# Optimization experiments

Hardware: AMD Instinct MI355X
Metric: run time of the kernel (lower is better)

The kernel has to match this reference:

```python
import jax, jax.numpy as jnp
from jax import lax
import numpy as np

D_MODEL = 1024
BATCH = 16
SEQ = 256
DEPTH = 2
DEC_BATCH = 2
DEC_SEQ = 2048

GRID_W = 64
EXPAND = 2
D_INNER = EXPAND * D_MODEL
D_A = D_INNER // 2
DK_A = 128
H_A = D_A // DK_A
DV_A = D_A // H_A
D_B = D_INNER // 2
HS_B = 64
H_B = D_B // HS_B
R_DECAY = 64
R_ICL = 64
D_C = D_INNER
H_C = 4
DH_C = D_C // H_C
CHUNK_A = 32
CHUNK_C = 64
N_EVEN = (DEPTH + 1) // 2
N_ODD = DEPTH // 2
SHIFT_W_B = 3 * D_B + 2 * R_DECAY + 2 * R_ICL
IN_EVEN = 5 * D_A + SHIFT_W_B + D_B
IN_ODD = 5 * D_C + 4 * H_C
EPS = 1e-6
GN_EPS_B = 64e-5
F32 = jnp.float32


def _split(x, sizes):
    return jnp.split(x, np.cumsum(sizes)[:-1].tolist(), axis=-1)


def _rms_norm(x, g):
    xf = x.astype(F32)
    y = xf * lax.rsqrt(jnp.mean(xf * xf, axis=-1, keepdims=True) + EPS)
    return (y * g.astype(F32)).astype(x.dtype)


def _head_rms(y, g):
    b, t = y.shape[:2]
    y = y * lax.rsqrt(jnp.mean(y * y, axis=-1, keepdims=True) + EPS)
    return y.reshape(b, t, -1) * g.astype(F32)


def _head_group_norm(y, g, bias):
    b, t = y.shape[:2]
    yc = y - jnp.mean(y, axis=-1, keepdims=True)
    yn = yc * lax.rsqrt(jnp.mean(yc * yc, axis=-1, keepdims=True) + GN_EPS_B)
    return yn.reshape(b, t, -1) * g.astype(F32) + bias.astype(F32)


def _ada(cond, w, b):
    m = jax.nn.silu(cond) @ w + b
    shift, scale, gate = jnp.split(m, 3, axis=-1)
    return shift[:, None], scale[:, None], gate[:, None]


def _centred_shift(p, mu):
    prev = jnp.pad(p[:, :-1], ((0, 0), (1, 0), (0, 0)))
    nxt = jnp.pad(p[:, 1:], ((0, 0), (0, 1), (0, 0)))
    return p + mu[0] * (prev - p) + mu[1] * (nxt - p)


def _flip(a):
    return jnp.flip(a, axis=1)


def _to_chunks(a, L):
    b, t = a.shape[:2]
    a = a.reshape((b, t // L, L) + a.shape[2:])
    return jnp.moveaxis(jnp.moveaxis(a, 1, 0), 2, 3)


def _from_chunks(a):
    a = jnp.moveaxis(jnp.moveaxis(a, 3, 2), 0, 1)
    return a.reshape((a.shape[0], a.shape[1] * a.shape[2]) + a.shape[3:])


def _hgrn2_chunked(q, k, v, log_f, s0):
    L = CHUNK_A
    causal = jnp.tril(jnp.ones((L, L), dtype=bool))[:, :, None]

    def step(S, blk):
        qc, kc, vc, gc = blk
        b = jnp.cumsum(gc, axis=2)
        o = jnp.einsum("bhtd,bhde->bhte", qc * jnp.exp(b), S)
        rel = jnp.where(causal, b[:, :, :, None, :] - b[:, :, None, :, :], -jnp.inf)
        att = jnp.einsum("bhtd,bhsd,bhtsd->bhts", qc, kc, jnp.exp(rel))
        o = o + jnp.einsum("bhts,bhse->bhte", att, vc)
        b_end = b[:, :, -1:, :]
        S = jnp.exp(b_end[:, :, 0, :, None]) * S + jnp.einsum("bhsd,bhse->bhde", kc * jnp.exp(b_end - b), vc)
        return S, o

    S, o = lax.scan(step, s0, tuple(_to_chunks(a, L) for a in (q, k, v, log_f)))
    return _from_chunks(o), S


def _rwkv7_scan(r, log_w, k, v, kk, a, s0):
    def step(S, inp):
        rt, lwt, kt, vt, kkt, at = inp
        sa = jnp.einsum("bhvk,bhk->bhv", S, kkt)
        S = (S * jnp.exp(lwt)[:, :, None, :] - sa[..., None] * (kkt * at)[:, :, None, :]
             + vt[..., None] * kt[:, :, None, :])
        return S, jnp.einsum("bhvk,bhk->bhv", S, rt)

    S, y = lax.scan(step, s0, tuple(jnp.moveaxis(t, 1, 0) for t in (r, log_w, k, v, kk, a)))
    return jnp.moveaxis(y, 0, 1), S


def _mlstm_chunked(q, k, v, log_i, log_f, C0, n0, m0):
    L = CHUNK_C
    causal = jnp.tril(jnp.ones((L, L), dtype=bool))

    def step(carry, blk):
        C, n, m = carry
        qc, kc, vc, ic, fc = blk
        b = jnp.cumsum(fc, axis=-1)
        log_d = jnp.where(causal, b[..., :, None] - b[..., None, :] + ic[..., None, :], -jnp.inf)
        log_prev = b + m[..., None]
        m_t = jnp.maximum(log_prev, jnp.max(log_d, axis=-1))
        w_prev = jnp.exp(log_prev - m_t)
        s = jnp.einsum("bhtd,bhsd->bhts", qc, kc) * jnp.exp(log_d - m_t[..., None])
        num = w_prev[..., None] * jnp.einsum("bhtd,bhde->bhte", qc, C) + jnp.einsum("bhts,bhse->bhte", s, vc)
        den = w_prev * jnp.einsum("bhtd,bhd->bht", qc, n) + jnp.sum(s, axis=-1)
        h = num / jnp.maximum(jnp.abs(den), jnp.exp(-m_t))[..., None]
        log_s = b[..., -1:] - b + ic
        m_new = jnp.maximum(b[..., -1] + m, jnp.max(log_s, axis=-1))
        w_s = jnp.exp(log_s - m_new[..., None])
        w_old = jnp.exp(b[..., -1] + m - m_new)
        C = w_old[..., None, None] * C + jnp.einsum("bhs,bhsd,bhse->bhde", w_s, kc, vc)
        n = w_old[..., None] * n + jnp.einsum("bhs,bhsd->bhd", w_s, kc)
        return (C, n, m_new), h

    (C, n, m), h = lax.scan(step, (C0, n0, m0), tuple(_to_chunks(a, L) for a in (q, k, v, log_i, log_f)))
    return _from_chunks(h), C, n, m


def _short_conv(x, w, b, rows):
    bsz, t, ch = x.shape
    w = w.astype(x.dtype)
    if rows is None:
        y = lax.conv_general_dilated(x, w[1][:, None, :], (1,), "SAME",
                                     dimension_numbers=("NWC", "WIO", "NWC"), feature_group_count=ch)
    else:
        y = lax.conv_general_dilated(x.reshape(bsz, rows, GRID_W, ch), w[:, :, None, :], (1, 1), "SAME",
                                     dimension_numbers=("NHWC", "HWIO", "NHWC"),
                                     feature_group_count=ch).reshape(bsz, t, ch)
    return y + b.astype(x.dtype)


def _hgrn_rwkv_mixer(h, w_in, w_out, lb, hg_g, mu, w0, w2, a0, a2, k_k, k_a, r_k, gn_g, gn_b, s_hgrn, s_rwkv):
    bsz, t, _ = h.shape
    q_a, i_a, ff_a, fb_a, z_a, sh_in, z_b = _split(h @ w_in, [D_A] * 5 + [SHIFT_W_B, D_B])
    heads = lambda a, nh: a.astype(F32).reshape(bsz, t, nh, -1)
    lb = lb.astype(F32)
    q = heads(q_a, H_A)
    v_a = heads(i_a, H_A)

    def hgrn_gate(f_pre):
        f = lb + (1.0 - lb) * jax.nn.sigmoid(f_pre.astype(F32))
        return heads(jnp.log(f), H_A), heads(1.0 - f, H_A)

    lf_f, k_f = hgrn_gate(ff_a)
    lf_b, k_b = hgrn_gate(fb_a)
    s_hgrn = s_hgrn.astype(F32)
    o_f, sa_f = _hgrn2_chunked(q, k_f, v_a, lf_f, s_hgrn[:, 0])
    o_b, sa_b = _hgrn2_chunked(_flip(q), _flip(k_b), _flip(v_a), _flip(lf_b), s_hgrn[:, 1])
    out_a = _head_rms(o_f + _flip(o_b), hg_g) * jax.nn.silu(z_a.astype(F32))
    sh = _centred_shift(sh_in.astype(F32), mu.astype(F32))
    r, k, v, wl_f, wl_b, al_f, al_b = _split(sh, [D_B] * 3 + [R_DECAY] * 2 + [R_ICL] * 2)
    kk = heads(k * k_k, H_B)
    kk = kk / jnp.maximum(jnp.sqrt(jnp.sum(kk * kk, axis=-1, keepdims=True)), 1e-12)
    r_h = heads(r, H_B)
    v_h = heads(v, H_B)
    s_rwkv = s_rwkv.astype(F32)

    def rwkv_dir(wl, al, d, rev):
        u = w0[d] + jnp.tanh(wl) @ w2[d]
        log_w = heads(-jnp.exp(-jax.nn.softplus(-u) - 0.5), H_B)
        a = jax.nn.sigmoid(a0[d] + al @ a2[d])
        kd = k * (1.0 + (a - 1.0) * k_a)
        a, kd = heads(a, H_B), heads(kd, H_B)
        bonus = jnp.sum(r_h * kd * r_k, axis=-1, keepdims=True) * v_h
        seq = (r_h, log_w, kd, v_h, kk, a)
        if rev:
            seq = tuple(_flip(x) for x in seq)
        y, s = _rwkv7_scan(*seq, s_rwkv[:, d])
        return (_flip(y) if rev else y), bonus, s

    y_f, bo_f, sr_f = rwkv_dir(wl_f, al_f, 0, False)
    y_b, bo_b, sr_b = rwkv_dir(wl_b, al_b, 1, True)
    out_b = (_head_group_norm(y_f + y_b, gn_g, gn_b) + (bo_f + bo_b).reshape(bsz, t, -1)) * jax.nn.silu(z_b.astype(F32))
    out = jnp.concatenate([out_a, out_b], axis=-1).astype(h.dtype) @ w_out
    return out, jnp.stack([sa_f, sa_b], axis=1), jnp.stack([sr_f, sr_b], axis=1)


def _mlstm_mixer(h, w_in, w_out, conv_w, conv_b, gate_b, norm_g, s_c, s_n, s_m, rows):
    bsz, t, _ = h.shape
    qk, v, o, z, gates = _split(h @ w_in, [2 * D_C, D_C, D_C, D_C, 4 * H_C])
    qk = jax.nn.silu(_short_conv(qk, conv_w, conv_b, rows)).astype(F32)
    heads = lambda a: a.astype(F32).reshape(bsz, t, H_C, DH_C)
    q = heads(qk[..., :D_C])
    k = heads(qk[..., D_C:]) * (DH_C ** -0.5)
    v = heads(v)
    g = gates.astype(F32).reshape(bsz, t, 4, H_C) + gate_b.astype(F32)
    s_c, s_n, s_m = s_c.astype(F32), s_n.astype(F32), s_m.astype(F32)

    def run(d, rev):
        seq = (q, k, v, g[:, :, d], jax.nn.log_sigmoid(g[:, :, 2 + d]))
        if rev:
            seq = tuple(_flip(a) for a in seq)
        hd, C, n, m = _mlstm_chunked(*seq, s_c[:, d], s_n[:, d], s_m[:, d])
        return (_flip(hd) if rev else hd), C, n, m

    h_f, c_f, n_f, m_f = run(0, False)
    h_b, c_b, n_b, m_b = run(1, True)
    y = jax.nn.sigmoid(heads(o)) * (h_f + h_b)
    y = _head_rms(y, norm_g) * jax.nn.silu(z.astype(F32))
    return (y.astype(h.dtype) @ w_out, jnp.stack([c_f, c_b], axis=1),
            jnp.stack([n_f, n_b], axis=1), jnp.stack([m_f, m_b], axis=1))


def setup_inputs(seed: int = 0) -> dict:
    key = jax.random.key(seed)
    ks = iter(jax.random.split(key, 48))
    nrm = lambda shape, s: jax.random.normal(next(ks), shape, F32) * s
    inp = {}
    inp["x_prompt"] = nrm((BATCH, SEQ, D_MODEL), 1.0)
    inp["x_sample"] = nrm((DEC_BATCH, DEC_SEQ, D_MODEL), 1.0)
    inp["c"] = nrm((DEC_BATCH, D_MODEL), 1.0)
    inp["state_hgrn"] = nrm((DEC_BATCH, N_EVEN, 2, H_A, DK_A, DV_A), 0.3)
    inp["state_rwkv"] = nrm((DEC_BATCH, N_EVEN, 2, H_B, HS_B, HS_B), 0.1)
    inp["state_mlstm_C"] = nrm((DEC_BATCH, N_ODD, 2, H_C, DH_C, DH_C), 0.05)
    inp["state_mlstm_n"] = nrm((DEC_BATCH, N_ODD, 2, H_C, DH_C), 0.1)
# ... rest of the reference not shown
```

## Files before the change

### kernel.hip

```cpp
#include <hip/hip_runtime.h>
#include <cstdio>
#include <cstdint>

#define LAS __attribute__((address_space(3)))
#define GAS __attribute__((address_space(1)))
typedef unsigned short bf16_t;
typedef short bf16x8 __attribute__((ext_vector_type(8)));
typedef float f32x4 __attribute__((ext_vector_type(4)));
typedef float f32x2 __attribute__((ext_vector_type(2)));
typedef unsigned u32x4 __attribute__((ext_vector_type(4)));
typedef unsigned u32x2 __attribute__((ext_vector_type(2)));

namespace pg8 {
#define PG8_LAS __attribute__((address_space(3)))
constexpr int BM = 256, BK = 64, HALF = 128, HTB = HALF * BK * 2, STAGE_BYTES = 8 * HTB, NXCD = 8, WGM = 8;

__host__ __device__ __forceinline__ int lds_byte(int r, int c) { const int st = (r >> 4) * 2 + (c >> 5), rr = r & 15, cc = c & 31, ob = rr * 64 + cc * 2; return st * 1024 + (ob ^ (((ob >> 9) & 1) << 5)); }
__host__ __device__ __forceinline__ void stage_rc(int b, int& R, int& C) { const int st = b / 1024, sb = b % 1024, swz = sb ^ (((sb >> 9) & 1) << 5); R = (st >> 1) * 16 + swz / 64; C = (st & 1) * 32 + (swz % 64) / 2; }
__host__ __device__ __forceinline__ int perm32(int rho) { const int n = rho >> 4, i = rho & 15; return 8 * (i >> 2) + 4 * n + (i & 3); }

struct Unit { int pm, pn, ks; };
struct Gemm { const bf16_t* A; const bf16_t* Bt; int M, N, K, ld; };

struct StaticOrder {
// ... 201 lines not shown
constexpr float EPS = 1e-6f, GN_EPS = 64e-5f;
constexpr size_t OUT_Y = 0, OUT_HGRN = 8388608, OUT_RWKV = 12582912, OUT_C = 14680064, OUT_N = 48234496, OUT_M = 48300032;
constexpr size_t MiB = 1u << 20;
constexpr size_t WS_CTL = 0, CTL_ZERO_BYTES = 64 * 1024;
constexpr size_t WS_MOD = 1 * MiB;
constexpr size_t WS_GW = 1 * MiB + 512 * 1024;
constexpr size_t WS_GATES = 1 * MiB + 768 * 1024;
constexpr size_t WS_WINE = 4 * MiB;
constexpr size_t WS_WOUTE = 24 * MiB;
constexpr size_t WS_WINO = 28 * MiB;
constexpr size_t WS_WOUTO = 48 * MiB;
constexpr size_t WS_XN = 52 * MiB;
constexpr size_t WS_X1 = 68 * MiB;
constexpr size_t WS_PROJ = 100 * MiB;
constexpr size_t WS_OF = 260 * MiB, WS_OB = 292 * MiB;
constexpr size_t WS_QKC = 260 * MiB;
constexpr size_t WS_YF = 324 * MiB, WS_YB = 356 * MiB;
constexpr size_t WS_HF = 324 * MiB, WS_HB = 388 * MiB;
constexpr size_t WS_U4 = 260 * MiB;
constexpr size_t WS_RS = 324 * MiB, WS_KS = 340 * MiB, WS_KKS = 356 * MiB;
constexpr size_t WS_RWREC = 388 * MiB;
constexpr size_t WS_Y = 564 * MiB;
constexpr size_t WS_PART = 596 * MiB;
constexpr size_t WS_BS = 660 * MiB;
constexpr size_t WS_GT = 662 * MiB;
constexpr size_t WS_DEN = 662 * MiB + 512 * 1024;
constexpr size_t WS_V = 664 * MiB;
constexpr size_t WS_LR = 680 * MiB;
constexpr size_t WS_W2B = 684 * MiB;
constexpr size_t WS_HQA0 = 52 * MiB, WS_HKT0 = 68 * MiB, WS_HQA1 = 84 * MiB, WS_HKT1 = 616 * MiB;
constexpr size_t WS_HSC = 632 * MiB;
constexpr size_t WS_MP = 686 * MiB;
constexpr size_t WS_MLREC = 596 * MiB;
constexpr size_t WS_END = 687 * MiB;
constexpr int CW_Q0 = 64, CW_Q2 = 192, CW_Q1 = 1024, CW_BAR = 4096;

struct Args { const float* in[33]; float* out; unsigned char* ws; int ph_lo, ph_hi; };

__device__ __forceinline__ float bf2f(unsigned short u) { return __uint_as_float((unsigned)u << 16); }
typedef __bf16 bf16x2_t __attribute__((ext_vector_type(2)));
__device__ __forceinline__ unsigned pk2(float lo, float hi) { const f32x2 v = {lo, hi}; const bf16x2_t b = __builtin_convertvector(v, bf16x2_t); return __builtin_bit_cast(unsigned, b); }
__device__ __forceinline__ unsigned f2bf(float f) { return (unsigned)__builtin_bit_cast(unsigned short, (__bf16)f); }
__device__ __forceinline__ float sigm(float x) { return 1.f / (1.f + __expf(-x)); }
__device__ __forceinline__ float silu(float x) { return x / (1.f + __expf(-x)); }
__device__ __forceinline__ void tok_info(int m, int& t, int& T, int& cr) {
    if (m < 4096) { t = m & 255; T = 256; cr = 0; } else { const int mm = m - 4096; t = mm & 2047; T = 2048; cr = 1 + (mm >> 11); }
}
__device__ __forceinline__ const float* x_row(const Args& a, int m) { return m < 4096 ? a.in[0] + (size_t)m * DM : a.in[1] + (size_t)(m - 4096) * DM; }
template <int CTRL> __device__ __forceinline__ float dpp_mov(float v) { return __uint_as_float((unsigned)__builtin_amdgcn_update_dpp(0, (int)__float_as_uint(v), CTRL, 0xF, 0xF, false)); }
__device__ __forceinline__ float row16_sum(float v) {
    v += dpp_mov<0xB1>(v);
    v += dpp_mov<0x4E>(v);
    v += dpp_mov<0x141>(v);
    v += dpp_mov<0x140>(v);
    return v;
}
__device__ __forceinline__ float bflo(unsigned u) { return __uint_as_float(u << 16); }
__device__ __forceinline__ float bfhi(unsigned u) { return __uint_as_float(u & 0xffff0000u); }
__device__ __forceinline__ float quad_sum(float v) { v += dpp_mov<0xB1>(v); v += dpp_mov<0x4E>(v); return v; }
__device__ __forceinline__ float oct_sum(float v) { v = quad_sum(v); v += dpp_mov<0x141>(v); return v; }
__device__ __forceinline__ float wave_sum(float v) {
    v = row16_sum(v);
    const int vi = (int)__float_as_uint(v);
    const float s0 = __uint_as_float((unsigned)__builtin_amdgcn_readlane(vi, 0)), s1 = __uint_as_float((unsigned)__builtin_amdgcn_readlane(vi, 16));
    const float s2 = __uint_as_float((unsigned)__builtin_amdgcn_readlane(vi, 32)), s3 = __uint_as_float((unsigned)__builtin_amdgcn_readlane(vi, 48));
    return (s0 + s1) + (s2 + s3);
// ... 387 lines not shown
            _Pragma("unroll") for (int ks = 0; ks < 4; ++ks) { const bf16x8 af = *(const LAS bf16x8*)(Qi + (16 * tt + r16) * 272 + (32 * ks + 8 * q) * 2); const bf16x8 bf = *(const LAS bf16x8*)(St + (16 * w + r16) * 272 + (32 * ks + 8 * q) * 2); \
                oacc[tt] = __builtin_amdgcn_mfma_f32_16x16x32_bf16(af, bf, oacc[tt], 0, 0, 0); } } \
        bf16x8 vf[8]; \
        _Pragma("unroll") for (int j = 0; j < 8; ++j) vf[j] = tr_frag(Vi, 0, 16 * j, q, r16); \
        const bf16x8 kta = tr_frag(Ki, 0, 16 * w, q, r16); \
        __syncthreads();                                             \
        { const bf16x8 vown = tr_frag(Vi, 0, 16 * w, q, r16);        \
          _Pragma("unroll") for (int tt = 0; tt < 2; ++tt) { const bf16x8 pf_ = *(const LAS bf16x8*)(Pm + (16 * tt + r16) * 80 + q * 16); \
              oacc[tt] = __builtin_amdgcn_mfma_f32_16x16x32_bf16(pf_, vown, oacc[tt], 0, 0, 0); \
              _Pragma("unroll") for (int r = 0; r < 4; ++r) { const int ii = (c) * 32 + 16 * tt + 4 * q + r; const int t = dir ? (T - 1 - ii) : ii; \
                  O[(size_t)(base + t) * 1024 + h * 128 + 16 * w + r16] = (bf16_t)f2bf(oacc[tt][r]); } } } \
        _Pragma("unroll") for (int j = 0; j < 8; ++j) { f32x4 t4 = (f32x4){0.f, 0.f, 0.f, 0.f}; t4 = __builtin_amdgcn_mfma_f32_16x16x32_bf16(kta, vf[j], t4, 0, 0, 0); \
            _Pragma("unroll") for (int r = 0; r < 4; ++r) Sacc[j][r] = ebe##X[r] * Sacc[j][r] + ecc##X[r] * t4[r]; } \
        if ((c) + 1 < cend) { HG_STORE_ST(ebm##X); HG_WRITE(rq##X, rk##X, rv##X, ((c) + 1) & 1); } \
        HG_BUNDLE(X, (c) + 2); \
    } while (0)
    for (int c = cbeg; c < cend; c += 2) { HG_CHUNK(A, c); HG_CHUNK(B, c + 1); }
#undef HG_CHUNK
#undef HG_BUNDLE
#undef HG_LOADIMG
#undef HG_WRITE
#undef HG_SCAL
#undef HG_GTB
#undef HG_STORE_ST
    if (!is_sample) { float* so = a.out + OUT_HGRN + ((size_t)((seq * 2 + dir) * 8 + h) * 128) * 128;
#pragma unroll
        for (int j = 0; j < 8; ++j)
#pragma unroll
            for (int r = 0; r < 4; ++r) so[(size_t)(16 * w + 4 * q + r) * 128 + 16 * j + r16] = Sacc[j][r]; }
    __syncthreads();
}

constexpr int RWS_STAGE = 32768;
__device__ __forceinline__ void rwkv_scan_block(const Args& a, LAS unsigned char* lds, int tid, int rid0, int nrec, int is_sample) {
    const int lane = tid & 63, wave = __builtin_amdgcn_readfirstlane(tid >> 6);
    const int rsel = nrec == 2 ? wave >> 2 : 0, vt = wave & 3, nf = 3 * nrec;
    const bool comp = nrec == 2 || wave < 4;
    const int lf0 = nrec == 2 ? vt * 6 : wave * 3;
    const int rid = rid0 + rsel, h = rid & 15, dir = (rid >> 4) & 1, seq = rid >> 5;
    const int T = is_sample ? 2048 : 256, base = is_sample ? 4096 + seq * 2048 : seq * 256;
    const int nblk = T / 32, gtb0 = base / 32;
    const int q = lane >> 4, r16 = lane & 15;
    LAS unsigned char* SA = lds + wave * 4096; LAS unsigned char* UA = SA + 2304;
    LAS unsigned char* stg = lds + RWS_STAGE + rsel * 24576 + lane * 16;
    bf16_t* Y = (bf16_t*)(a.ws + (dir ? WS_YB : WS_YF));
    f32x4 S[4];
    if (is_sample) { const float* sp = a.in[4] + (size_t)((seq * 2 + dir) * 16 + h) * 4096;
#pragma unroll
        for (int kt = 0; kt < 4; ++kt)
#pragma unroll
            for (int r = 0; r < 4; ++r) S[kt][r] = sp[(size_t)(16 * vt + 4 * q + r) * 64 + 16 * kt + r16];
    } else {
#pragma unroll
        for (int kt = 0; kt < 4; ++kt) S[kt] = (f32x4){0.f, 0.f, 0.f, 0.f};
    }
#define RW_REC(c) (a.ws + WS_RWREC + (size_t)(((gtb0 + (dir ? nblk - 1 - (c) : (c))) * 16 + h) * 2 + dir) * RW_RECSZ)
#define RW_FR(rec, f) (*(const bf16x8*)((rec) + (f) * 1024 + lane * 16))
#define RW_LF(buf, f) (*(const LAS bf16x8*)(stg + (buf) * 49152 + (f) * 1024))
#define RW_GLOAD(g, rec) do { _Pragma("unroll") for (int i_ = 0; i_ < 6; ++i_) if (i_ < nf) g[i_] = *(const u32x4*)((rec) + (lf0 + i_) * 1024 + lane * 16); } while (0)
#define RW_GWRITE(g, buf) do { _Pragma("unroll") for (int i_ = 0; i_ < 6; ++i_) if (i_ < nf) *(LAS u32x4*)(stg + (buf) * 49152 + (lf0 + i_) * 1024) = g[i_]; } while (0)
    u32x4 gA[6], gB[6]; bf16x8 VA; float we[4];
#pragma unroll
    for (int i = 0; i < 6; ++i) { gA[i] = (u32x4){0u, 0u, 0u, 0u}; gB[i] = gA[i]; }
    { const unsigned char* rec0 = RW_REC(0); const unsigned char* rec1 = RW_REC(1);
      RW_GLOAD(gB, rec0); RW_GLOAD(gA, rec1);
      VA = RW_FR(rec0, 24 + vt);
#pragma unroll
      for (int x = 0; x < 4; ++x) we[x] = *(const float*)(rec0 + 28672 + (16 * x + r16) * 4);
      RW_GWRITE(gB, 0); }
// ... 33 lines not shown
#undef RW_STEP
#undef RW_GLOAD
#undef RW_GWRITE
#undef RW_LF
#undef RW_REC
#undef RW_FR
    if (!is_sample) { float* so = a.out + OUT_RWKV + (size_t)((seq * 2 + dir) * 16 + h) * 4096;
#pragma unroll
        for (int kt = 0; kt < 4; ++kt)
#pragma unroll
            for (int r = 0; r < 4; ++r) so[(size_t)(16 * vt + 4 * q + r) * 64 + 16 * kt + r16] = S[kt][r]; }
}

__device__ __forceinline__ int queue_pop(unsigned* head, volatile LAS unsigned* slot, int tid) {
    __syncthreads();
    if (tid == 0) slot[0] = __hip_atomic_fetch_add(head, 1u, __ATOMIC_RELAXED, __HIP_MEMORY_SCOPE_AGENT);
    __syncthreads();
    return (int)slot[0];
}

__device__ __forceinline__ void phase_scans_even(const Args& a, LAS unsigned char* lds, int tid, int qoff) {
    unsigned* head = (unsigned*)(a.ws + WS_CTL) + CW_Q0 + qoff;
    volatile LAS unsigned* slot = (volatile LAS unsigned*)(lds + MISC_OFF);
    const int lane = tid & 63, wave = __builtin_amdgcn_readfirstlane(tid >> 6);
    for (;;) {
        int task = queue_pop(head, slot, tid);
        if (task >= 1408) break;
        if (task >= 128 && task < 896) { LAS float* scr = (LAS float*)(lds + wave * 16384); const int r = (task - 128) * 8 + wave;
            if (r < 5120) p0_transpose_item(a.in[27], IN_ODD, 1024, 320, (bf16_t*)(a.ws + WS_WINO), scr, r, lane);
            else p0_transpose_item(a.in[28], 1024, 2048, 32, (bf16_t*)(a.ws + WS_WOUTO), scr, r - 5120, lane);
            continue; }
        const bool is_h = task < 64 || (task >= 896 && task < 1152);
        if (is_h) { const int is_sample = task < 64; const int k = is_sample ? task & 31 : task - 896; hgrn_task(a, lds, tid, k >> 4, is_sample, (k >> 3) & 1, k & 7, 1 - (task >> 5)); }
        else { const int is_sample = task < 128; rwkv_scan_block(a, lds, tid, is_sample ? task - 64 : 2 * (task - 1152), is_sample ? 1 : 2, is_sample); }
    }
}

__device__ __forceinline__ void phase_combine_even(const Args& a, int lane, int wave, int G) {
    const int gw = blockIdx.x * NWAVES + wave, NGW = G * NWAVES;
    const bf16_t* OF = (const bf16_t*)(a.ws + WS_OF); const bf16_t* OB = (const bf16_t*)(a.ws + WS_OB);
    const bf16_t* YF = (const bf16_t*)(a.ws + WS_YF); const bf16_t* YB = (const bf16_t*)(a.ws + WS_YB);
    const bf16_t* P = (const bf16_t*)(a.ws + WS_PROJ); const bf16_t* V = (const bf16_t*)(a.ws + WS_V); const float* BS = (const float*)(a.ws + WS_BS);
    bf16_t* Yo = (bf16_t*)(a.ws + WS_Y);
    const int c0 = 16 * lane, hh = lane >> 2;
    f32x4 hg4[4], gg4[4], gb4[4];
#pragma unroll
    for (int q = 0; q < 4; ++q) { hg4[q] = *(const f32x4*)(a.in[16] + c0 + 4 * q); gg4[q] = *(const f32x4*)(a.in[25] + c0 + 4 * q); gb4[q] = *(const f32x4*)(a.in[26] + c0 + 4 * q); }
    for (int m = gw; m < NTOK; m += NGW) {
        f32x4 of[4], ob[4], yf[4], yb[4]; u32x4 za[2], zb[2], vv[2], rof[2], rob[2], ryf[2], ryb[2];
#pragma unroll
        for (int x = 0; x < 2; ++x) { rof[x] = *(const u32x4*)(OF + (size_t)m * 1024 + c0 + 8 * x); rob[x] = *(const u32x4*)(OB + (size_t)m * 1024 + c0 + 8 * x);
            ryf[x] = *(const u32x4*)(YF + (size_t)m * 1024 + c0 + 8 * x); ryb[x] = *(const u32x4*)(YB + (size_t)m * 1024 + c0 + 8 * x); }
#pragma unroll
        for (int x = 0; x < 2; ++x) { za[x] = *(const u32x4*)(P + (size_t)m * IN_EVEN + 4096 + c0 + 8 * x); zb[x] = *(const u32x4*)(P + (size_t)m * IN_EVEN + 8448 + c0 + 8 * x); vv[x] = *(const u32x4*)(V + (size_t)m * 1024 + c0 + 8 * x); }
#pragma unroll
        for (int q = 0; q < 4; ++q) { const int x = q >> 1, j = (q & 1) * 2;
            of[q] = (f32x4){bflo(rof[x][j]), bfhi(rof[x][j]), bflo(rof[x][j + 1]), bfhi(rof[x][j + 1])}; ob[q] = (f32x4){bflo(rob[x][j]), bfhi(rob[x][j]), bflo(rob[x][j + 1]), bfhi(rob[x][j + 1])};
            yf[q] = (f32x4){bflo(ryf[x][j]), bfhi(ryf[x][j]), bflo(ryf[x][j + 1]), bfhi(ryf[x][j + 1])}; yb[q] = (f32x4){bflo(ryb[x][j]), bfhi(ryb[x][j]), bflo(ryb[x][j + 1]), bfhi(ryb[x][j + 1])}; }
        const float bon = BS[(size_t)m * 16 + hh] + BS[(size_t)NTOK * 16 + (size_t)m * 16 + hh];
        float ss = 0.f;
#pragma unroll
        for (int q = 0; q < 4; ++q) { of[q] = of[q] + ob[q]; ss += (of[q].x * of[q].x + of[q].y * of[q].y) + (of[q].z * of[q].z + of[q].w * of[q].w); }
        const float rs = rsqrtf(oct_sum(ss) * (1.f / 128.f) + EPS);
        { unsigned w[8];
#pragma unroll
          for (int q = 0; q < 4; ++q) { const unsigned z01 = za[q >> 1][(q & 1) * 2], z23 = za[q >> 1][(q & 1) * 2 + 1]; const f32x4 o = of[q] * rs * hg4[q];
              w[2 * q] = pk2(o.x * silu(bflo(z01)), o.y * silu(bfhi(z01))); w[2 * q + 1] = pk2(o.z * silu(bflo(z23)), o.w * silu(bfhi(z23))); }
// ... 109 lines not shown
#pragma unroll
        for (int i = 0; i < 32; ++i) { B += logsig(gf[i]); Gm = fmaxf(Gm, gi[i] - B); } }
    float m = is_sample ? a.in[7][(seq * 2 + dir) * 4 + h] : 0.f;
    for (int c = 0; c < nch; ++c) { const float Bc = __shfl(B, c), Gc = __shfl(Gm, c);
        if (lane == 0) MP[rid * 64 + c] = m;
        m = Bc + fmaxf(m, Gc); }
    if (!is_sample && lane == 0) a.out[OUT_M + (seq * 2 + dir) * 4 + h] = m;
}
__device__ __forceinline__ void mlstm_sp_job(const Args& a, LAS unsigned char* wl, int lane, int gtb, int h) {
    const bf16_t* QKC = (const bf16_t*)(a.ws + WS_QKC); const float* GT = (const float*)(a.ws + WS_GT); const float* MP = (const float*)(a.ws + WS_MP);
    const int m0 = gtb * 32, is_sample = m0 >= 4096;
    const int seq = is_sample ? (m0 - 4096) >> 11 : m0 >> 8, T = is_sample ? 2048 : 256, base = is_sample ? 4096 + seq * 2048 : seq * 256;
    const int tb = (m0 - base) >> 5, nblk = T / 32, q = lane >> 4, r16 = lane & 15;
    LAS unsigned char* PL = wl; LAS float* sc = (LAS float*)(wl + 2560);
    f32x4 S[2][2];
#pragma unroll
    for (int x = 0; x < 2; ++x)
#pragma unroll
        for (int y = 0; y < 2; ++y) S[x][y] = (f32x4){0.f, 0.f, 0.f, 0.f};
#pragma unroll 1
    for (int kg = 0; kg < 4; ++kg) { bf16x8 qf[2][4], kf[2][4];
#pragma unroll
        for (int x = 0; x < 2; ++x)
#pragma unroll
            for (int k4 = 0; k4 < 4; ++k4) { const bf16_t* row = QKC + (size_t)(m0 + 16 * x + r16) * 4096 + h * 512 + 32 * (4 * kg + k4) + 8 * q;
                qf[x][k4] = *(const bf16x8*)row; kf[x][k4] = *(const bf16x8*)(row + 2048); }
        __builtin_amdgcn_sched_barrier(0);
#pragma unroll
        for (int k4 = 0; k4 < 4; ++k4)
#pragma unroll
            for (int x = 0; x < 2; ++x)
#pragma unroll
                for (int y = 0; y < 2; ++y) S[x][y] = __builtin_amdgcn_mfma_f32_16x16x32_bf16(qf[x][k4], kf[y][k4], S[x][y], 0, 0, 0); }
#pragma unroll
    for (int dir = 0; dir < 2; ++dir) {
        const int rid = is_sample ? (seq * 2 + dir) * 4 + h : 16 + (seq * 2 + dir) * 4 + h, c = dir ? nblk - 1 - tb : tb;
        const float m_prev = MP[rid * 64 + c];
        unsigned char* rec = a.ws + WS_MLREC + (size_t)(rid * 64 + c) * ML_RECSZ;
        { const int i = lane & 31, t = dir ? 31 - i : i;
          const float li = GT[(size_t)(m0 + t) * 16 + dir * 4 + h], lf = logsig(GT[(size_t)(m0 + t) * 16 + (2 + dir) * 4 + h]);
          float b = lf;
#pragma unroll
          for (int o = 1; o < 32; o <<= 1) { const float x = __shfl_up(b, o, 32); if (i >= o) b += x; }
          const float g = li - b; float G = g;
#pragma unroll
          for (int o = 1; o < 32; o <<= 1) { const float x = __shfl_up(G, o, 32); if (i >= o) G = fmaxf(G, x); }
          const float M = fmaxf(m_prev, G), Mend = __shfl(M, 31);
          if (lane < 32) { sc[i] = g; sc[32 + i] = M;
              *(float*)(rec + 2048 + i * 4) = __expf(m_prev - M); *(float*)(rec + 2176 + i * 4) = __expf(g - Mend); *(float*)(rec + 2304 + i * 4) = __expf(-(b + M));
              if (lane == 0) *(float*)(rec + 2432) = __expf(m_prev - Mend); } }
#pragma unroll
        for (int x = 0; x < 2; ++x)
#pragma unroll
            for (int y = 0; y < 2; ++y)
#pragma unroll
                for (int r = 0; r < 4; ++r) { const int t = 16 * x + 4 * q + r, s = 16 * y + r16; const int i = dir ? 31 - t : t, j = dir ? 31 - s : s;
                    const float v = (j <= i) ? S[x][y][r] * __expf(sc[j] - sc[32 + i]) : 0.f;
                    *(LAS unsigned short*)(PL + i * 80 + j * 2) = (unsigned short)f2bf(v); }
#pragma unroll
        for (int x = 0; x < 2; ++x) *(bf16x8*)(rec + x * 1024 + lane * 16) = *(const LAS bf16x8*)(PL + (16 * x + r16) * 80 + 8 * q * 2);
    }
}
__device__ __forceinline__ void phase_mlstm_pre(const Args& a, LAS unsigned char* lds, int lane, int wave, int G) {
    const int gw = blockIdx.x * NWAVES + wave, NGW = G * NWAVES;
    for (int job = gw; job < 256 * 4; job += NGW) mlstm_sp_job(a, lds + wave * 3072, lane, job >> 2, job & 3);
}
// ... 3 lines not shown
#define ML_TR 1
#endif
typedef short s16x4 __attribute__((ext_vector_type(4)));
constexpr int M2_QS = 0, M2_KS = 33280, M2_PS = 66560, M2_VT = 132096;
template <bool DEN>
__device__ __forceinline__ void mlstm_scan_task(const Args& a, LAS unsigned char* lds, int tid, int seq, int is_sample, int dir, int h, int sl) {
    constexpr int ne = DEN ? 1 : 4;
    const bf16_t* QKC = (const bf16_t*)(a.ws + WS_QKC); const bf16_t* P = (const bf16_t*)(a.ws + WS_PROJ);
    bf16_t* H = (bf16_t*)(a.ws + (dir ? WS_HB : WS_HF)); float* DN = (float*)(a.ws + WS_DEN) + (size_t)dir * NTOK * 4;
    const int T = is_sample ? 2048 : 256, base = is_sample ? 4096 + seq * 2048 : seq * 256, nch = T / 32;
    const int rid = is_sample ? (seq * 2 + dir) * 4 + h : 16 + (seq * 2 + dir) * 4 + h;
    const unsigned char* rec0 = a.ws + WS_MLREC + (size_t)rid * 64 * ML_RECSZ;
    asm volatile("" : "+v"(tid));
    const int lane = tid & 63, w = __builtin_amdgcn_readfirstlane(tid >> 6), tt = w & 1, et = w >> 1, q = lane >> 4, r16 = lane & 15;
    LAS unsigned char* Qs = lds + M2_QS; LAS unsigned char* Ks = lds + M2_KS; LAS unsigned char* PS = lds + M2_PS; LAS unsigned char* VT = lds + M2_VT;
    const size_t sb = (size_t)((seq * 2 + dir) * 4 + h);
    f32x4 Cacc[4][4];
    if (is_sample && !DEN) { const float* src = a.in[5] + (sb * 512) * 512 + sl * 64;
        for (int i = tid; i < 512 * 16; i += NT) { const int d = i >> 4, c4 = i & 15; *(LAS f32x4*)(lds + d * 272 + c4 * 16) = *(const f32x4*)(src + (size_t)d * 512 + 4 * c4); }
        __syncthreads(); }
#pragma unroll
    for (int dt = 0; dt < 4; ++dt)
#pragma unroll
        for (int e = 0; e < 4; ++e)
#pragma unroll
            for (int r = 0; r < 4; ++r) { float v = 0.f;
                if (is_sample) { if (DEN) { if (e == 0) v = (r16 == 0) ? a.in[6][sb * 512 + 64 * w + 16 * dt + 4 * q + r] : 0.f; }
                                 else v = *(const LAS float*)(lds + (64 * w + 16 * dt + 4 * q + r) * 272 + (16 * e + r16) * 4); }
                Cacc[dt][e][r] = v; }
    __syncthreads();
    if (DEN) { for (int i = tid; i < 5120; i += NT) ((LAS unsigned*)VT)[i] = 0u;
        __syncthreads();
        if (tid < 80) *(LAS unsigned short*)(VT + (tid >= 40 ? 10240 : 0) + (tid % 40) * 2) = (unsigned short)0x3F80; }
    u32x4 pq[4], pk_[4]; u32x4 pv = (u32x4){0u, 0u, 0u, 0u}; float pws = 0.f;
#define M2_LOAD(c) do { const unsigned char* rc = rec0 + (size_t)(c) * ML_RECSZ; \
        _Pragma("unroll") for (int i = 0; i < 4; ++i) { const int idx = tid + 512 * i; const int j = idx >> 6, c16 = idx & 63; const int ii = (c) * 32 + j; const int t = dir ? (T - 1 - ii) : ii; \
        const bf16_t* row = QKC + (size_t)(base + t) * 4096 + h * 512 + c16 * 8; pq[i] = *(const u32x4*)row; pk_[i] = *(const u32x4*)(row + 2048); } \
        if (!DEN && tid < 256) { const int j = tid & 31, c16 = tid >> 5; const int ii = (c) * 32 + j; const int t = dir ? (T - 1 - ii) : ii; \
            pv = *(const u32x4*)(P + (size_t)(base + t) * IN_ODD_MAIN + 4096 + h * 512 + sl * 64 + c16 * 8); pws = *(const float*)(rc + 2176 + j * 4); } \
        if (DEN && tid < 32) pws = *(const float*)(rc + 2176 + tid * 4); } while (0)
#define M2_STORE(buf) do { LAS unsigned char* vb = VT + (buf) * 10240; \
        _Pragma("unroll") for (int i = 0; i < 4; ++i) { const int idx = tid + 512 * i; const int j = idx >> 6, c16 = idx & 63; \
            *(LAS u32x4*)(Qs + j * ML_PITCH + c16 * 16) = pq[i]; *(LAS u32x4*)(Ks + j * ML_PITCH + c16 * 16) = pk_[i]; } \
        if (!DEN && tid < 256) { const int j = tid & 31, c16 = tid >> 5; const unsigned vv[4] = {pv.x, pv.y, pv.z, pv.w}; \
            _Pragma("unroll") for (int i = 0; i < 4; ++i) { const int e0 = c16 * 8 + 2 * i; \
                *(LAS unsigned short*)(vb + e0 * 80 + j * 2) = (unsigned short)(vv[i] & 0xffffu); *(LAS unsigned short*)(vb + (e0 + 1) * 80 + j * 2) = (unsigned short)(vv[i] >> 16); \
                *(LAS unsigned short*)(vb + 5120 + e0 * 80 + j * 2) = (unsigned short)f2bf(bflo(vv[i]) * pws); *(LAS unsigned short*)(vb + 5120 + (e0 + 1) * 80 + j * 2) = (unsigned short)f2bf(bfhi(vv[i]) * pws); } } \
        if (DEN && tid < 32) *(LAS unsigned short*)(vb + 5120 + tid * 2) = (unsigned short)f2bf(pws); } while (0)
    LAS float* wold_s = (LAS float*)(lds + 152576);
    if (tid < nch) wold_s[tid] = *(const float*)(rec0 + (size_t)tid * ML_RECSZ + 2432);
    M2_LOAD(0);
    M2_STORE(0);
    __syncthreads();
    for (int c = 0; c < nch; ++c) {
        const unsigned char* rc = rec0 + (size_t)c * ML_RECSZ;
        const int buf = c & 1;
        bf16x8 pfrag = (bf16x8){0, 0, 0, 0, 0, 0, 0, 0}; float wp[4] = {0.f, 0.f, 0.f, 0.f}, cl[4] = {0.f, 0.f, 0.f, 0.f};
        if (et < ne) { pfrag = *(const bf16x8*)(rc + tt * 1024 + lane * 16);
#pragma unroll
            for (int r = 0; r < 4; ++r) { wp[r] = *(const float*)(rc + 2048 + (16 * tt + 4 * q + r) * 4); if constexpr (DEN) cl[r] = *(const float*)(rc + 2304 + (16 * tt + 4 * q + r) * 4); } }
        const float w_old = wold_s[c];
        if (c + 1 < nch) M2_LOAD(c + 1);
#pragma unroll
        for (int x = 0; x < 2; ++x) { f32x4 part[4];
#pragma unroll
          for (int e = 0; e < 4; ++e) part[e] = (f32x4){0.f, 0.f, 0.f, 0.f};
#pragma unroll
          for (int s = 0; s < 2; ++s) {
              const LAS unsigned char* qp = Qs + (16 * x + r16) * ML_PITCH + (64 * w + 32 * s + 4 * q) * 2;
              const u32x2 lo = *(const LAS u32x2*)qp, hi = *(const LAS u32x2*)(qp + 32);
              const u32x4 af = (u32x4){lo.x, lo.y, hi.x, hi.y};
#pragma unroll
              for (int e = 0; e < 4; ++e) if (e < ne) { u32x4 bfr; bfr.x = pk2(Cacc[2 * s][e][0], Cacc[2 * s][e][1]); bfr.y = pk2(Cacc[2 * s][e][2], Cacc[2 * s][e][3]);
                  bfr.z = pk2(Cacc[2 * s + 1][e][0], Cacc[2 * s + 1][e][1]); bfr.w = pk2(Cacc[2 * s + 1][e][2], Cacc[2 * s + 1][e][3]);
                  part[e] = __builtin_amdgcn_mfma_f32_16x16x32_bf16(__builtin_bit_cast(bf16x8, af), __builtin_bit_cast(bf16x8, bfr), part[e], 0, 0, 0); } }
#pragma unroll
          for (int e = 0; e < 4; ++e) if (e < ne) *(LAS u32x2*)(PS + ((w * 2 + x) * 4 + e) * 512 + lane * 8) = (u32x2){pk2(part[e][0], part[e][1]), pk2(part[e][2], part[e][3])};
          __builtin_amdgcn_sched_barrier(0); }
#pragma unroll
        for (int dt = 0; dt < 4; ++dt)
#pragma unroll
            for (int e = 0; e < 4; ++e) Cacc[dt][e] *= w_old;
        { bf16x8 bfr[4];
#pragma unroll
          for (int e = 0; e < 4; ++e) if (e < ne) bfr[e] = *(const LAS bf16x8*)(VT + buf * 10240 + 5120 + (16 * e + r16) * 80 + q * 16);
#pragma unroll
          for (int dt = 0; dt < 4; ++dt) {
#if ML_TR
              const LAS unsigned char* kp = Ks + (8 * q + (r16 >> 2)) * ML_PITCH + (64 * w + 16 * dt + 4 * (r16 & 3)) * 2;
              const s16x4 t0 = __builtin_amdgcn_ds_read_tr16_b64_v4i16((LAS s16x4*)kp), t1 = __builtin_amdgcn_ds_read_tr16_b64_v4i16((LAS s16x4*)(kp + 4 * ML_PITCH));
              const bf16x8 afv = (bf16x8){t0[0], t0[1], t0[2], t0[3], t1[0], t1[1], t1[2], t1[3]};
              const u32x4 af = __builtin_bit_cast(u32x4, afv);
#else
              unsigned kx[8];
#pragma unroll
              for (int j = 0; j < 8; ++j) kx[j] = *(const LAS unsigned short*)(Ks + (8 * q + j) * ML_PITCH + (64 * w + 16 * dt + r16) * 2);
              const u32x4 af = (u32x4){kx[0] | (kx[1] << 16), kx[2] | (kx[3] << 16), kx[4] | (kx[5] << 16), kx[6] | (kx[7] << 16)};
#endif
#pragma unroll
              for (int e = 0; e < 4; ++e) if (e < ne) Cacc[dt][e] = __builtin_amdgcn_mfma_f32_16x16x32_bf16(__builtin_bit_cast(bf16x8, af), bfr[e], Cacc[dt][e], 0, 0, 0);
              __builtin_amdgcn_sched_barrier(0); } }
        __syncthreads();
        if (et < ne) { f32x4 n4 = (f32x4){0.f, 0.f, 0.f, 0.f};
#pragma unroll
            for (int ww = 0; ww < 8; ++ww) { const u32x2 pp = *(const LAS u32x2*)(PS + ((ww * 2 + tt) * 4 + et) * 512 + lane * 8); n4 += (f32x4){bflo(pp.x), bfhi(pp.x), bflo(pp.y), bfhi(pp.y)}; }
#pragma unroll
            for (int r = 0; r < 4; ++r) n4[r] *= wp[r];
            const bf16x8 vf = *(const LAS bf16x8*)(VT + buf * 10240 + (16 * et + r16) * 80 + q * 16);
            n4 = __builtin_amdgcn_mfma_f32_16x16x32_bf16(pfrag, vf, n4, 0, 0, 0);
#pragma unroll
            for (int r = 0; r < 4; ++r) { const int ii = c * 32 + 16 * tt + 4 * q + r; const int t = dir ? (T - 1 - ii) : ii;
                if (DEN) { if (r16 == 0) DN[(size_t)(base + t) * 4 + h] = fmaxf(fabsf(n4[r]), cl[r]); }
                else H[(size_t)(base + t) * 2048 + h * 512 + sl * 64 + 16 * et + r16] = (bf16_t)f2bf(n4[r]); } }
        if (c + 1 < nch) M2_STORE(buf ^ 1);
        __syncthreads();
    }
#undef M2_LOAD
#undef M2_STORE
    if (!is_sample) {
        if (DEN) {
#pragma unroll
            for (int dt = 0; dt < 4; ++dt)
#pragma unroll
                for (int r = 0; r < 4; ++r) if (r16 == 0) a.out[OUT_N + sb * 512 + 64 * w + 16 * dt + 4 * q + r] = Cacc[dt][0][r];
        } else {
#pragma unroll
            for (int dt = 0; dt < 4; ++dt)
#pragma unroll
                for (int e = 0; e < 4; ++e)
#pragma unroll
                    for (int r = 0; r < 4; ++r) *(LAS float*)(lds + (64 * w + 16 * dt + 4 * q + r) * 272 + (16 * e + r16) * 4) = Cacc[dt][e][r];
            __syncthreads();
            float* dst = a.out + OUT_C + (sb * 512) * 512 + sl * 64;
            for (int i = tid; i < 512 * 16; i += NT) { const int d = i >> 4, c4 = i & 15; *(f32x4*)(dst + (size_t)d * 512 + 4 * c4) = *(const LAS f32x4*)(lds + d * 272 + c4 * 16); }
        }
    }
    __syncthreads();
}

__device__ __forceinline__ void phase_scans_odd(const Args& a, LAS unsigned char* lds, int tid, int qoff) {
    const int xg = blockIdx.x & 7;
    unsigned* head = (unsigned*)(a.ws + WS_CTL) + CW_Q1 + qoff + 64 * xg;
    volatile LAS unsigned* slot = (volatile LAS unsigned*)(lds + MISC_OFF);
    for (;;) {
        const int task = queue_pop(head, slot, tid);
        if (task >= 162) break;
        const int rl = task / 9, k9 = task - rl * 9;
        const int is_sample = rl < 2; const int rec = is_sample ? xg * 2 + rl : xg * 16 + (rl - 2);
        const int h = rec & 3, dir = (rec >> 2) & 1, seq = rec >> 3;
        if (k9 == 8) mlstm_scan_task<true>(a, lds, tid, seq, is_sample, dir, h, 0); else mlstm_scan_task<false>(a, lds, tid, seq, is_sample, dir, h, k9);
    }
// ... 195 lines not shown
```

Measured before the change: 1.282 ms.

## Pre-pack mLSTM Q/K MFMA fragments in global memory and drop per-chunk LDS staging

An earlier phase now writes Q and K for each 32-token block into a fragment-ordered global buffer (WS_QKF), already laid out as MFMA operands. The mLSTM recurrence then loads those fragments straight into registers instead of staging Q/K through LDS and gathering K with 16-bit reads. The backward direction is handled by lane remapping plus alignbit half-swaps. The partial-sum buffer is double-buffered so one __syncthreads per chunk can be removed, and the rwkv scan is templated on nrec so the compiler sees constant trip counts. The cost is extra global traffic and workspace for the packed copy.

```diff
diff --git a/kernel.hip b/kernel.hip
--- a/kernel.hip
+++ b/kernel.hip
@@ -257,6 +257,7 @@
 constexpr size_t WS_HSC = 632 * MiB;
 constexpr size_t WS_MP = 686 * MiB;
 constexpr size_t WS_MLREC = 596 * MiB;
+constexpr size_t WS_QKF = 420 * MiB;
 constexpr size_t WS_END = 687 * MiB;
 constexpr int CW_Q0 = 64, CW_Q2 = 192, CW_Q1 = 1024, CW_BAR = 4096;
 
@@ -710,9 +711,10 @@
 }
 
 constexpr int RWS_STAGE = 32768;
-__device__ __forceinline__ void rwkv_scan_block(const Args& a, LAS unsigned char* lds, int tid, int rid0, int nrec, int is_sample) {
+template <int nrec>
+__device__ __forceinline__ void rwkv_scan_block(const Args& a, LAS unsigned char* lds, int tid, int rid0, int is_sample) {
     const int lane = tid & 63, wave = __builtin_amdgcn_readfirstlane(tid >> 6);
-    const int rsel = nrec == 2 ? wave >> 2 : 0, vt = wave & 3, nf = 3 * nrec;
+    constexpr int nf = 3 * nrec; const int rsel = nrec == 2 ? wave >> 2 : 0, vt = wave & 3;
     const bool comp = nrec == 2 || wave < 4;
     const int lf0 = nrec == 2 ? vt * 6 : wave * 3;
     const int rid = rid0 + rsel, h = rid & 15, dir = (rid >> 4) & 1, seq = rid >> 5;
@@ -812,7 +814,8 @@
             continue; }
         const bool is_h = task < 64 || (task >= 896 && task < 1152);
         if (is_h) { const int is_sample = task < 64; const int k = is_sample ? task & 31 : task - 896; hgrn_task(a, lds, tid, k >> 4, is_sample, (k >> 3) & 1, k & 7, 1 - (task >> 5)); }
-        else { const int is_sample = task < 128; rwkv_scan_block(a, lds, tid, is_sample ? task - 64 : 2 * (task - 1152), is_sample ? 1 : 2, is_sample); }
+        else if (task < 128) rwkv_scan_block<1>(a, lds, tid, task - 64, 1);
+        else rwkv_scan_block<2>(a, lds, tid, 2 * (task - 1152), 0);
     }
 }
 
@@ -988,6 +991,20 @@
             for (int x = 0; x < 2; ++x)
 #pragma unroll
                 for (int y = 0; y < 2; ++y) S[x][y] = __builtin_amdgcn_mfma_f32_16x16x32_bf16(qf[x][k4], kf[y][k4], S[x][y], 0, 0, 0); }
+    { unsigned char* fb = a.ws + WS_QKF + (size_t)((gtb * 4 + h) * 64) * 1024 + lane * 16;
+#pragma unroll 1
+      for (int w8 = 0; w8 < 8; ++w8) { u32x2 lo[4], hi[4]; unsigned kx[4][8];
+#pragma unroll
+          for (int xs = 0; xs < 4; ++xs) { const bf16_t* p = QKC + (size_t)(m0 + 16 * (xs >> 1) + r16) * 4096 + h * 512 + 64 * w8 + 32 * (xs & 1) + 4 * q; lo[xs] = *(const u32x2*)p; hi[xs] = *(const u32x2*)(p + 16); }
+#pragma unroll
+          for (int dt = 0; dt < 4; ++dt)
+#pragma unroll
+              for (int e = 0; e < 8; ++e) kx[dt][e] = *(const unsigned short*)(QKC + (size_t)(m0 + 8 * q + e) * 4096 + 2048 + h * 512 + 64 * w8 + 16 * dt + r16);
+          __builtin_amdgcn_sched_barrier(0);
+#pragma unroll
+          for (int xs = 0; xs < 4; ++xs) *(u32x4*)(fb + (w8 * 4 + xs) * 1024) = (u32x4){lo[xs].x, lo[xs].y, hi[xs].x, hi[xs].y};
+#pragma unroll
+          for (int dt = 0; dt < 4; ++dt) *(u32x4*)(fb + (32 + w8 * 4 + dt) * 1024) = (u32x4){kx[dt][0] | (kx[dt][1] << 16), kx[dt][2] | (kx[dt][3] << 16), kx[dt][4] | (kx[dt][5] << 16), kx[dt][6] | (kx[dt][7] << 16)}; } }
 #pragma unroll
     for (int dir = 0; dir < 2; ++dir) {
         const int rid = is_sample ? (seq * 2 + dir) * 4 + h : 16 + (seq * 2 + dir) * 4 + h, c = dir ? nblk - 1 - tb : tb;
@@ -1057,16 +1074,20 @@
     if (DEN) { for (int i = tid; i < 5120; i += NT) ((LAS unsigned*)VT)[i] = 0u;
         __syncthreads();
         if (tid < 80) *(LAS unsigned short*)(VT + (tid >= 40 ? 10240 : 0) + (tid % 40) * 2) = (unsigned short)0x3F80; }
-    u32x4 pq[4], pk_[4]; u32x4 pv = (u32x4){0u, 0u, 0u, 0u}; float pws = 0.f;
-#define M2_LOAD(c) do { const unsigned char* rc = rec0 + (size_t)(c) * ML_RECSZ; \
-        _Pragma("unroll") for (int i = 0; i < 4; ++i) { const int idx = tid + 512 * i; const int j = idx >> 6, c16 = idx & 63; const int ii = (c) * 32 + j; const int t = dir ? (T - 1 - ii) : ii; \
-        const bf16_t* row = QKC + (size_t)(base + t) * 4096 + h * 512 + c16 * 8; pq[i] = *(const u32x4*)row; pk_[i] = *(const u32x4*)(row + 2048); } \
+    u32x4 Qf[4], Kf[4]; u32x4 pv = (u32x4){0u, 0u, 0u, 0u}; float pws = 0.f;
+    const unsigned char* fbase = a.ws + WS_QKF + (size_t)h * 65536;
+    const int gtb0 = base >> 5;
+    const int qlane = dir ? (q * 16 + 15 - r16) : lane, klane = dir ? ((3 - q) * 16 + r16) : lane;
+#define M2_FB(c) (fbase + (size_t)(gtb0 + (dir ? nch - 1 - (c) : (c))) * 262144)
+#define M2_LOADQ(c) do { const unsigned char* fb_ = M2_FB(c) + (w * 4) * 1024 + qlane * 16; \
+        _Pragma("unroll") for (int xs = 0; xs < 4; ++xs) Qf[xs] = *(const u32x4*)(fb_ + (dir ? (xs ^ 2) : xs) * 1024); } while (0)
+#define M2_LOADK(c) do { const unsigned char* fb_ = M2_FB(c) + (32 + w * 4) * 1024 + klane * 16; \
+        _Pragma("unroll") for (int dt = 0; dt < 4; ++dt) Kf[dt] = *(const u32x4*)(fb_ + dt * 1024); } while (0)
+#define M2_LOADV(c) do { const unsigned char* rc_ = rec0 + (size_t)(c) * ML_RECSZ; \
         if (!DEN && tid < 256) { const int j = tid & 31, c16 = tid >> 5; const int ii = (c) * 32 + j; const int t = dir ? (T - 1 - ii) : ii; \
-            pv = *(const u32x4*)(P + (size_t)(base + t) * IN_ODD_MAIN + 4096 + h * 512 + sl * 64 + c16 * 8); pws = *(const float*)(rc + 2176 + j * 4); } \
-        if (DEN && tid < 32) pws = *(const float*)(rc + 2176 + tid * 4); } while (0)
-#define M2_STORE(buf) do { LAS unsigned char* vb = VT + (buf) * 10240; \
-        _Pragma("unroll") for (int i = 0; i < 4; ++i) { const int idx = tid + 512 * i; const int j = idx >> 6, c16 = idx & 63; \
-            *(LAS u32x4*)(Qs + j * ML_PITCH + c16 * 16) = pq[i]; *(LAS u32x4*)(Ks + j * ML_PITCH + c16 * 16) = pk_[i]; } \
+            pv = *(const u32x4*)(P + (size_t)(base + t) * IN_ODD_MAIN + 4096 + h * 512 + sl * 64 + c16 * 8); pws = *(const float*)(rc_ + 2176 + j * 4); } \
+        if (DEN && tid < 32) pws = *(const float*)(rc_ + 2176 + tid * 4); } while (0)
+#define M2_STOREV(buf) do { LAS unsigned char* vb = VT + (buf) * 10240; \
         if (!DEN && tid < 256) { const int j = tid & 31, c16 = tid >> 5; const unsigned vv[4] = {pv.x, pv.y, pv.z, pv.w}; \
             _Pragma("unroll") for (int i = 0; i < 4; ++i) { const int e0 = c16 * 8 + 2 * i; \
                 *(LAS unsigned short*)(vb + e0 * 80 + j * 2) = (unsigned short)(vv[i] & 0xffffu); *(LAS unsigned short*)(vb + (e0 + 1) * 80 + j * 2) = (unsigned short)(vv[i] >> 16); \
@@ -1074,74 +1095,72 @@
         if (DEN && tid < 32) *(LAS unsigned short*)(vb + 5120 + tid * 2) = (unsigned short)f2bf(pws); } while (0)
     LAS float* wold_s = (LAS float*)(lds + 152576);
     if (tid < nch) wold_s[tid] = *(const float*)(rec0 + (size_t)tid * ML_RECSZ + 2432);
-    M2_LOAD(0);
-    M2_STORE(0);
+    M2_LOADV(0);
+    M2_LOADQ(0); M2_LOADK(0);
+    M2_STOREV(0);
+    M2_LOADV(1);
     __syncthreads();
     for (int c = 0; c < nch; ++c) {
         const unsigned char* rc = rec0 + (size_t)c * ML_RECSZ;
-        const int buf = c & 1;
+        const int buf = c & 1, cn = c + 1 < nch ? c + 1 : c;
+        LAS unsigned char* PSc = PS + buf * 32768;
         bf16x8 pfrag = (bf16x8){0, 0, 0, 0, 0, 0, 0, 0}; float wp[4] = {0.f, 0.f, 0.f, 0.f}, cl[4] = {0.f, 0.f, 0.f, 0.f};
-        if (et < ne) { pfrag = *(const bf16x8*)(rc + tt * 1024 + lane * 16);
+        if (!DEN || et < ne) { pfrag = *(const bf16x8*)(rc + tt * 1024 + lane * 16);
 #pragma unroll
             for (int r = 0; r < 4; ++r) { wp[r] = *(const float*)(rc + 2048 + (16 * tt + 4 * q + r) * 4); if constexpr (DEN) cl[r] = *(const float*)(rc + 2304 + (16 * tt + 4 * q + r) * 4); } }
         const float w_old = wold_s[c];
-        if (c + 1 < nch) M2_LOAD(c + 1);
 #pragma unroll
         for (int x = 0; x < 2; ++x) { f32x4 part[4];
 #pragma unroll
           for (int e = 0; e < 4; ++e) part[e] = (f32x4){0.f, 0.f, 0.f, 0.f};
 #pragma unroll
           for (int s = 0; s < 2; ++s) {
-              const LAS unsigned char* qp = Qs + (16 * x + r16) * ML_PITCH + (64 * w + 32 * s + 4 * q) * 2;
-              const u32x2 lo = *(const LAS u32x2*)qp, hi = *(const LAS u32x2*)(qp + 32);
-              const u32x4 af = (u32x4){lo.x, lo.y, hi.x, hi.y};
+              const u32x4 af = Qf[x * 2 + s];
 #pragma unroll
               for (int e = 0; e < 4; ++e) if (e < ne) { u32x4 bfr; bfr.x = pk2(Cacc[2 * s][e][0], Cacc[2 * s][e][1]); bfr.y = pk2(Cacc[2 * s][e][2], Cacc[2 * s][e][3]);
                   bfr.z = pk2(Cacc[2 * s + 1][e][0], Cacc[2 * s + 1][e][1]); bfr.w = pk2(Cacc[2 * s + 1][e][2], Cacc[2 * s + 1][e][3]);
                   part[e] = __builtin_amdgcn_mfma_f32_16x16x32_bf16(__builtin_bit_cast(bf16x8, af), __builtin_bit_cast(bf16x8, bfr), part[e], 0, 0, 0); } }
 #pragma unroll
-          for (int e = 0; e < 4; ++e) if (e < ne) *(LAS u32x2*)(PS + ((w * 2 + x) * 4 + e) * 512 + lane * 8) = (u32x2){pk2(part[e][0], part[e][1]), pk2(part[e][2], part[e][3])};
+          for (int e = 0; e < 4; ++e) if (e < ne) *(LAS u32x2*)(PSc + ((w * 2 + x) * 4 + e) * 512 + lane * 8) = (u32x2){pk2(part[e][0], part[e][1]), pk2(part[e][2], part[e][3])};
           __builtin_amdgcn_sched_barrier(0); }
+        M2_LOADQ(cn);
 #pragma unroll
         for (int dt = 0; dt < 4; ++dt)
 #pragma unroll
             for (int e = 0; e < 4; ++e) Cacc[dt][e] *= w_old;
+        bf16x8 vf = (bf16x8){0, 0, 0, 0, 0, 0, 0, 0};
+        if (!DEN || et < ne) vf = *(const LAS bf16x8*)(VT + buf * 10240 + (16 * et + r16) * 80 + q * 16);
         { bf16x8 bfr[4];
 #pragma unroll
           for (int e = 0; e < 4; ++e) if (e < ne) bfr[e] = *(const LAS bf16x8*)(VT + buf * 10240 + 5120 + (16 * e + r16) * 80 + q * 16);
 #pragma unroll
           for (int dt = 0; dt < 4; ++dt) {
-#if ML_TR
-              const LAS unsigned char* kp = Ks + (8 * q + (r16 >> 2)) * ML_PITCH + (64 * w + 16 * dt + 4 * (r16 & 3)) * 2;
-              const s16x4 t0 = __builtin_amdgcn_ds_read_tr16_b64_v4i16((LAS s16x4*)kp), t1 = __builtin_amdgcn_ds_read_tr16_b64_v4i16((LAS s16x4*)(kp + 4 * ML_PITCH));
-              const bf16x8 afv = (bf16x8){t0[0], t0[1], t0[2], t0[3], t1[0], t1[1], t1[2], t1[3]};
-              const u32x4 af = __builtin_bit_cast(u32x4, afv);
-#else
-              unsigned kx[8];
-#pragma unroll
-              for (int j = 0; j < 8; ++j) kx[j] = *(const LAS unsigned short*)(Ks + (8 * q + j) * ML_PITCH + (64 * w + 16 * dt + r16) * 2);
-              const u32x4 af = (u32x4){kx[0] | (kx[1] << 16), kx[2] | (kx[3] << 16), kx[4] | (kx[5] << 16), kx[6] | (kx[7] << 16)};
-#endif
+              u32x4 af = Kf[dt];
+              if (dir) af = (u32x4){__builtin_amdgcn_alignbit(af.w, af.w, 16), __builtin_amdgcn_alignbit(af.z, af.z, 16), __builtin_amdgcn_alignbit(af.y, af.y, 16), __builtin_amdgcn_alignbit(af.x, af.x, 16)};
 #pragma unroll
               for (int e = 0; e < 4; ++e) if (e < ne) Cacc[dt][e] = __builtin_amdgcn_mfma_f32_16x16x32_bf16(__builtin_bit_cast(bf16x8, af), bfr[e], Cacc[dt][e], 0, 0, 0);
               __builtin_amdgcn_sched_barrier(0); } }
+        M2_LOADK(cn);
+        if (c + 1 < nch) M2_STOREV(buf ^ 1);
         __syncthreads();
-        if (et < ne) { f32x4 n4 = (f32x4){0.f, 0.f, 0.f, 0.f};
-#pragma unroll
-            for (int ww = 0; ww < 8; ++ww) { const u32x2 pp = *(const LAS u32x2*)(PS + ((ww * 2 + tt) * 4 + et) * 512 + lane * 8); n4 += (f32x4){bflo(pp.x), bfhi(pp.x), bflo(pp.y), bfhi(pp.y)}; }
+        if (!DEN || et < ne) { f32x4 n4 = (f32x4){0.f, 0.f, 0.f, 0.f};
+#pragma unroll
+            for (int ww = 0; ww < 8; ++ww) { const u32x2 pp = *(const LAS u32x2*)(PSc + ((ww * 2 + tt) * 4 + et) * 512 + lane * 8); n4 += (f32x4){bflo(pp.x), bfhi(pp.x), bflo(pp.y), bfhi(pp.y)}; }
 #pragma unroll
             for (int r = 0; r < 4; ++r) n4[r] *= wp[r];
-            const bf16x8 vf = *(const LAS bf16x8*)(VT + buf * 10240 + (16 * et + r16) * 80 + q * 16);
             n4 = __builtin_amdgcn_mfma_f32_16x16x32_bf16(pfrag, vf, n4, 0, 0, 0);
 #pragma unroll
             for (int r = 0; r < 4; ++r) { const int ii = c * 32 + 16 * tt + 4 * q + r; const int t = dir ? (T - 1 - ii) : ii;
                 if (DEN) { if (r16 == 0) DN[(size_t)(base + t) * 4 + h] = fmaxf(fabsf(n4[r]), cl[r]); }
                 else H[(size_t)(base + t) * 2048 + h * 512 + sl * 64 + 16 * et + r16] = (bf16_t)f2bf(n4[r]); } }
-        if (c + 1 < nch) M2_STORE(buf ^ 1);
-        __syncthreads();
-    }
-#undef M2_LOAD
-#undef M2_STORE
+        if (c + 2 < nch) M2_LOADV(c + 2);
+    }
+    __syncthreads();
+#undef M2_FB
+#undef M2_LOADQ
+#undef M2_LOADK
+#undef M2_LOADV
+#undef M2_STOREV
     if (!is_sample) {
         if (DEN) {
 #pragma unroll
```

After: 1.260 ms. About the same (-1.7%).
